# Kernel optimization log

Hardware: AMD Instinct MI355X
Metric: run time of the kernel (lower is better)

The kernel has to match this reference:

```python
import math
import jax, jax.numpy as jnp
from jax import lax

D_MODEL = 1024
BATCH = 8
SEQ = 2048
DEPTH = 2
DEC_BATCH = 128
DEC_SEQ = 1
PAST_LEN = 16384

H_RET = 4
DK_RET = 128
DV_RET = 256
H_GDN = 4
DK_GDN = 128
DV_GDN = 256
CONV_W = 4
H_X = 4
HD_X = 256
N_MEM = 256
D_FF = 2816
CHUNK = 64
ROPE_BASE = 10000.0
EPS = 1e-6

RET_QK = H_RET * DK_RET
RET_V = H_RET * DV_RET
GDN_QK = H_GDN * DK_GDN
GDN_V = H_GDN * DV_GDN
CONV_DIM = 2 * GDN_QK + GDN_V
X_W = H_X * HD_X
_W_IN_SIZES = (RET_QK, RET_QK, RET_V, RET_V, CONV_DIM, GDN_V, H_GDN, H_GDN, X_W, 3 * D_MODEL)
W_IN_DIM = sum(_W_IN_SIZES)
W_IN_SPLITS = tuple(sum(_W_IN_SIZES[:i]) for i in range(1, len(_W_IN_SIZES)))


def rms_norm(x, gain=None):
    xf = x.astype(jnp.float32)
    y = xf * lax.rsqrt(jnp.mean(xf * xf, axis=-1, keepdims=True) + EPS)
    if gain is not None:
        y = y * gain.astype(jnp.float32)
    return y.astype(x.dtype)


def l2_normalize(x):
    return x * lax.rsqrt(jnp.sum(x * x, axis=-1, keepdims=True) + EPS)


def swiglu(x, w_in, w_out):
    gate, up = jnp.split(x @ w_in, 2, axis=-1)
    return (jax.nn.silu(gate) * up) @ w_out


def rotary(x, pos):
    half = x.shape[-1] // 2
    inv_freq = ROPE_BASE ** (-jnp.arange(half, dtype=jnp.float32) / half)
    ang = pos.astype(jnp.float32)[:, None] * inv_freq[None, :]
    cos = jnp.cos(ang)[:, None, :]
    sin = jnp.sin(ang)[:, None, :]
    x1, x2 = x[..., :half], x[..., half:]
    return jnp.concatenate([x1 * cos - x2 * sin, x1 * sin + x2 * cos], axis=-1)


def heads_first(t):
    return jnp.swapaxes(t, 1, 2)


def chunk_decay_scan(q, k, v, g, beta, s0):
    b_, h_, L, dk = q.shape
    dv = v.shape[-1]
    c = min(CHUNK, L)
    n = -(-L // c)
    pad = n * c - L
    if pad:
        q, k, v = (jnp.pad(t, ((0, 0), (0, 0), (0, pad), (0, 0))) for t in (q, k, v))
        g = jnp.pad(g, ((0, 0), (0, 0), (0, pad)))
        if beta is not None:
            beta = jnp.pad(beta, ((0, 0), (0, 0), (0, pad)))
    q, k, v = (t.reshape(b_, h_, n, c, t.shape[-1]) for t in (q, k, v))
    b = jnp.cumsum(g.reshape(b_, h_, n, c), axis=-1)
    causal = jnp.tril(jnp.ones((c, c), dtype=bool))
    decay = jnp.exp(jnp.where(causal, b[..., :, None] - b[..., None, :], -jnp.inf))
    attn = jnp.einsum('bhncd,bhnmd->bhncm', q, k) * decay
    q_dec = q * jnp.exp(b)[..., None]
    k_dec = k * jnp.exp(b[..., -1:] - b)[..., None]
    chunk_decay = jnp.exp(b[..., -1])
    if beta is None:
        xs = (q_dec, k_dec, v, attn, chunk_decay)
    else:
        beta = beta.reshape(b_, h_, n, c)[..., None]
        k_beta = k * beta
        strict = jnp.tril(jnp.ones((c, c), dtype=bool), -1)
        a = jnp.where(strict, jnp.einsum('bhncd,bhnmd->bhncm', k_beta, k) * decay, 0.0)
        rhs = jnp.concatenate([v * beta, k_beta * jnp.exp(b)[..., None]], axis=-1)
        sol = lax.linalg.triangular_solve(a, rhs, left_side=True, lower=True, unit_diagonal=True)
        xs = (q_dec, k_dec, sol[..., :dv], attn, chunk_decay, sol[..., dv:])
    xs = tuple(jnp.moveaxis(t, 2, 0) for t in xs)

    def step(s, inp):
        q_c, k_c, u_c, a_c, d_c = inp[:5]
        v_new = u_c if beta is None else u_c - jnp.einsum('bhcd,bhde->bhce', inp[5], s)
        o_c = jnp.einsum('bhcd,bhde->bhce', q_c, s) + jnp.einsum('bhcm,bhme->bhce', a_c, v_new)
        s = s * d_c[..., None, None] + jnp.einsum('bhcd,bhce->bhde', k_c, v_new)
        return s, o_c

    s_fin, o = lax.scan(step, s0.astype(jnp.float32), xs)
    o = jnp.moveaxis(o, 0, 2).reshape(b_, h_, n * c, dv)[:, :, :L]
    return o, s_fin


def retention_branch(q_raw, k_raw, v_raw, g_raw, pos, s0):
    bsz, L, _ = q_raw.shape
    f32 = jnp.float32
    q = rotary(q_raw.astype(f32).reshape(bsz, L, H_RET, DK_RET), pos)
    k = rotary(k_raw.astype(f32).reshape(bsz, L, H_RET, DK_RET), pos) * DK_RET ** -0.5
    v = v_raw.astype(f32).reshape(bsz, L, H_RET, DV_RET)
    log_gamma = jnp.log1p(-jnp.exp2(-5.0 - jnp.arange(H_RET, dtype=f32)))
    g = jnp.broadcast_to(log_gamma[None, :, None], (bsz, H_RET, L))
    o, s = chunk_decay_scan(heads_first(q), heads_first(k), heads_first(v), g, None, s0)
    o = heads_first(rms_norm(o)).reshape(bsz, L, RET_V)
    return (jax.nn.silu(g_raw.astype(f32)) * o).astype(q_raw.dtype), s


def gated_delta_branch(qkv_raw, z_raw, a_raw, b_raw, conv_buf, conv_w, a_log, dt_bias, norm_w, s0):
    bsz, L, _ = qkv_raw.shape
    f32 = jnp.float32
    full = jnp.concatenate([conv_buf.astype(qkv_raw.dtype), qkv_raw], axis=1)
    conv = sum(full[:, j:j + L] * conv_w[j] for j in range(CONV_W))
    new_buf = full[:, L:]
    qkv = jax.nn.silu(conv.astype(f32))
    q, k, v = jnp.split(qkv, [GDN_QK, 2 * GDN_QK], axis=-1)
    q = l2_normalize(q.reshape(bsz, L, H_GDN, DK_GDN)) * DK_GDN ** -0.5
    k = l2_normalize(k.reshape(bsz, L, H_GDN, DK_GDN))
    v = v.reshape(bsz, L, H_GDN, DV_GDN)
    beta = jax.nn.sigmoid(b_raw.astype(f32))
    g = -jnp.exp(a_log.astype(f32)) * jax.nn.softplus(a_raw.astype(f32) + dt_bias.astype(f32))
    o, s = chunk_decay_scan(heads_first(q), heads_first(k), heads_first(v),
                            jnp.swapaxes(g, 1, 2), jnp.swapaxes(beta, 1, 2), s0)
    o = rms_norm(heads_first(o), norm_w)
    z = z_raw.astype(f32).reshape(bsz, L, H_GDN, DV_GDN)
    o = (o * jax.nn.silu(z)).reshape(bsz, L, GDN_V)
    return o.astype(qkv_raw.dtype), s, new_buf


def memory_attention(q_raw, mem_k, mem_v):
    bsz, L, _ = q_raw.shape
    q = q_raw.reshape(bsz, L, H_X, HD_X)
    s = jnp.einsum('blhd,bmhd->bhlm', q, mem_k.astype(q.dtype)).astype(jnp.float32) * HD_X ** -0.5
    prob = jax.nn.softmax(s, axis=-1).astype(q.dtype)
    o = jnp.einsum('bhlm,bmhd->blhd', prob, mem_v.astype(q.dtype))
    return o.reshape(bsz, L, X_W)


def token_mixing(xn, pos, mem_k, mem_v, s_ret, s_gdn, conv_buf, p):
    bsz, L, _ = xn.shape
    r_q, r_k, r_v, r_g, g_qkv, g_z, g_a, g_b, m_q, gates = jnp.split(xn @ p['w_in'], W_IN_SPLITS, axis=-1)
    o_ret, s_ret = retention_branch(r_q, r_k, r_v, r_g, pos, s_ret)
    o_gdn, s_gdn, conv_buf = gated_delta_branch(g_qkv, g_z, g_a, g_b, conv_buf, p['gdn_conv_w'],
                                                p['gdn_a_log'], p['gdn_dt_bias'], p['gdn_norm'], s_gdn)
    o_mem = memory_attention(m_q, mem_k, mem_v)
    gate = jax.nn.sigmoid(gates.astype(jnp.float32)).astype(xn.dtype).reshape(bsz, L, 3, D_MODEL)
    merged = (gate[:, :, 0] * (o_ret @ p['w_branch_ret'])
              + gate[:, :, 1] * (o_gdn @ p['w_branch_gdn'])
              + gate[:, :, 2] * (o_mem @ p['w_branch_mem']))
    return merged @ p['w_out'], s_ret, s_gdn, conv_buf


def decoder_layer(x, pos, mem_k, mem_v, s_ret, s_gdn, conv_buf, p):
    h = x + 0.5 * rms_norm(swiglu(rms_norm(x, p['n_ffn1_pre']), p['ffn1_w_in'], p['ffn1_w_out']), p['n_ffn1_post'])
    m, s_ret, s_gdn, conv_buf = token_mixing(rms_norm(h, p['n_mix_pre']), pos, mem_k, mem_v,
                                             s_ret, s_gdn, conv_buf, p)
    h = h + rms_norm(m, p['n_mix_post'])
    h = h + 0.5 * rms_norm(swiglu(rms_norm(h, p['n_ffn2_pre']), p['ffn2_w_in'], p['ffn2_w_out']), p['n_ffn2_post'])
    return h, s_ret, s_gdn, conv_buf


def setup_inputs(seed: int = 0) -> dict:
    key = jax.random.key(seed)
    keys = iter(jax.random.split(key, 40))

    def nrm(shape, scale):
        return scale * jax.random.normal(next(keys), shape, jnp.float32)

    def gain(width=D_MODEL):
        return 1.0 + nrm((DEPTH, width), 0.02)

    a_log = jnp.log(jax.random.uniform(next(keys), (DEPTH, H_GDN), jnp.float32, 1.0, 16.0))
    dt = jnp.exp(jax.random.uniform(next(keys), (DEPTH, H_GDN), jnp.float32, math.log(1e-3), math.log(1e-1)))
    dt_bias = dt + jnp.log(-jnp.expm1(-dt))
    return {
        'x_prompt': nrm((BATCH, SEQ, D_MODEL), 1.0),
        'x_sample': nrm((DEC_BATCH, DEC_SEQ, D_MODEL), 1.0),
        'mem_prompt': nrm((BATCH, N_MEM, D_MODEL), 1.0),
        'state_ret': nrm((DEPTH, DEC_BATCH, H_RET, DK_RET, DV_RET), 0.5),
        'state_gdn': nrm((DEPTH, DEC_BATCH, H_GDN, DK_GDN, DV_GDN), 0.5),
        'state_conv': nrm((DEPTH, DEC_BATCH, CONV_W - 1, CONV_DIM), 1.0),
        'cache_mem_k': nrm((DEPTH, DEC_BATCH, N_MEM, H_X, HD_X), 1.0),
        'cache_mem_v': nrm((DEPTH, DEC_BATCH, N_MEM, H_X, HD_X), 1.0),
        'norm_ffn1_pre': gain(),
        'norm_ffn1_post': gain(),
        'ffn1_w_in': nrm((DEPTH, D_MODEL, 2 * D_FF), D_MODEL ** -0.5),
        'ffn1_w_out': nrm((DEPTH, D_FF, D_MODEL), D_FF ** -0.5),
        'norm_mix_pre': gain(),
        'norm_mix_post': gain(),
        'w_in': nrm((DEPTH, D_MODEL, W_IN_DIM), D_MODEL ** -0.5),
        'gdn_conv_w': nrm((DEPTH, CONV_W, CONV_DIM), 0.5),
        'gdn_a_log': a_log,
        'gdn_dt_bias': dt_bias,
        'gdn_norm': gain(DV_GDN),
        'norm_mem': gain(),
        'w_mem_k': nrm((DEPTH, D_MODEL, X_W), D_MODEL ** -0.5),
        'w_mem_v': nrm((DEPTH, D_MODEL, X_W), D_MODEL ** -0.5),
        'w_branch_ret': nrm((DEPTH, RET_V, D_MODEL), RET_V ** -0.5),
        'w_branch_gdn': nrm((DEPTH, GDN_V, D_MODEL), GDN_V ** -0.5),
        'w_branch_mem': nrm((DEPTH, X_W, D_MODEL), X_W ** -0.5),
        'w_out': nrm((DEPTH, D_MODEL, D_MODEL), D_MODEL ** -0.5),
        'norm_ffn2_pre': gain(),
        'norm_ffn2_post': gain(),
        'ffn2_w_in': nrm((DEPTH, D_MODEL, 2 * D_FF), D_MODEL ** -0.5),
        'ffn2_w_out': nrm((DEPTH, D_FF, D_MODEL), D_FF ** -0.5),
    }


def reference(x_prompt, x_sample, mem_prompt, state_ret, state_gdn, state_conv, cache_mem_k, cache_mem_v,
              norm_ffn1_pre, norm_ffn1_post, ffn1_w_in, ffn1_w_out, norm_mix_pre, norm_mix_post, w_in,
              gdn_conv_w, gdn_a_log, gdn_dt_bias, gdn_norm, norm_mem, w_mem_k, w_mem_v,
              w_branch_ret, w_branch_gdn, w_branch_mem, w_out, norm_ffn2_pre, norm_ffn2_post,
              ffn2_w_in, ffn2_w_out):
    f32 = jnp.float32
    dt = x_prompt.dtype
    bp, sp = x_prompt.shape[0], x_prompt.shape[1]
    ss = x_sample.shape[1]
    pos_prompt = jnp.arange(sp)
    pos_sample = PAST_LEN + jnp.arange(ss)
    hp, hs = x_prompt, x_sample
    ret_p, gdn_p, conv_p, mk_p, mv_p, ret_s, gdn_s, conv_s = ([] for _ in range(8))
    for l in range(DEPTH):
        p = dict(n_ffn1_pre=norm_ffn1_pre[l], n_ffn1_post=norm_ffn1_post[l],
                 ffn1_w_in=ffn1_w_in[l], ffn1_w_out=ffn1_w_out[l],
                 n_mix_pre=norm_mix_pre[l], n_mix_post=norm_mix_post[l], w_in=w_in[l],
                 gdn_conv_w=gdn_conv_w[l], gdn_a_log=gdn_a_log[l], gdn_dt_bias=gdn_dt_bias[l],
                 gdn_norm=gdn_norm[l], w_branch_ret=w_branch_ret[l], w_branch_gdn=w_branch_gdn[l],
# ... rest of the reference not shown
```

## Files before the change

kernel.hip:

```cpp
#include <hip/hip_runtime.h>
#include <cstdio>
#include <cstdint>

#define LAS __attribute__((address_space(3)))
#define GAS __attribute__((address_space(1)))
typedef unsigned short bf16_t;
typedef short bf16x8 __attribute__((ext_vector_type(8)));
typedef short bf16x4 __attribute__((ext_vector_type(4)));
typedef float f32x4 __attribute__((ext_vector_type(4)));
typedef float f32x2 __attribute__((ext_vector_type(2)));
typedef unsigned u32x4 __attribute__((ext_vector_type(4)));
typedef unsigned u32x2 __attribute__((ext_vector_type(2)));
typedef __bf16 bf16x2_t __attribute__((ext_vector_type(2)));
typedef GAS unsigned gu32;

constexpr int D = 1024, SEQ = 2048, NB = 8, MP = NB * SEQ, MS = 128, MREAL = MP + MS, MPAD = 16640;
constexpr int DFF = 2816, NFFI = 2 * DFF, NWIN = 10240, WIN_RAW = 10248;
constexpr int NH = 4, DK = 128, DV = 256, CH = 64, NCH = SEQ / CH, NMEM = 256, CONVD = 2048;
constexpr int PC_RQ = 0, PC_RK = 512, PC_RV = 1024, PC_RG = 2048, PC_GQKV = 3072, PC_GZ = 5120, PC_MQ = 6144, PC_GATE = 7168;
constexpr float EPS = 1e-6f;
constexpr int PAST_LEN = 16384;

__device__ __forceinline__ unsigned f2bf(float f) { unsigned u = __builtin_bit_cast(unsigned, f); return (u + 0x7fffu + ((u >> 16) & 1u)) >> 16; }
__device__ __forceinline__ float bf2f(unsigned b) { return __builtin_bit_cast(float, b << 16); }
// ... 531 lines not shown
                u32x2 w; w.x = pk2(o[0] * qd, o[1] * qd); w.y = pk2(o[2] * qd, o[3] * qd); *(u32x2*)(qb + s * 1024 + g0 * 256 + half * 8) = w;
                w.x = pk2(o[4] * qd, o[5] * qd); w.y = pk2(o[6] * qd, o[7] * qd); *(u32x2*)(qb + s * 1024 + (g0 + 1) * 256 + half * 8) = w; }
        }
        const float ksc = 0.08838834764831845f;
#pragma unroll
        for (int e = 0; e < 8; ++e) { const unsigned w1 = k1[e >> 1], w2 = k2[e >> 1]; const float x1 = (e & 1) ? bf2f(w1 >> 16) : bf2f(w1 & 0xffffu), x2 = (e & 1) ? bf2f(w2 >> 16) : bf2f(w2 & 0xffffu);
            kf[i * 132 + d0 + e] = (x1 * cs[e] - x2 * sn[e]) * ksc; kf[i * 132 + 64 + d0 + e] = (x1 * sn[e] + x2 * cs[e]) * ksc; }
    }
#pragma unroll
    for (int r = 0; r < 4; ++r) { const int p = tid + 512 * r, row = p >> 5, c8 = (p & 31) * 8;
        *(LAS u32x4*)(vs + row * 264 + c8) = *(const u32x4*)(F.PROJ() + (size_t)(m0 + row) * NWIN + PC_RV + h * DV + c8); }
    __syncthreads();
    {
        const int d = tid >> 2, i0 = (tid & 3) * 16; unsigned w[8];
#pragma unroll
        for (int r = 0; r < 16; r += 2) { const float v0 = kf[(i0 + r) * 132 + d] * fexp(lg * (float)(63 - (i0 + r))), v1 = kf[(i0 + r + 1) * 132 + d] * fexp(lg * (float)(62 - (i0 + r))); w[r >> 1] = pk2(v0, v1); }
        unsigned char* kb = F.RCH() + (size_t)ci * RCH_BYTES + RCH_KDT + (d >> 4) * 2048 + (d & 15) * 16 + (i0 >> 5) * 1024 + ((i0 & 31) >> 3) * 256;
        *(u32x4*)kb = (u32x4){w[0], w[1], w[2], w[3]}; *(u32x4*)(kb + 256) = (u32x4){w[4], w[5], w[6], w[7]};
    }
    {
        const int e = tid >> 1, i0 = (tid & 1) * 32; unsigned w[16];
#pragma unroll
        for (int r = 0; r < 32; r += 2) w[r >> 1] = (unsigned)vs[(i0 + r) * 264 + e] | ((unsigned)vs[(i0 + r + 1) * 264 + e] << 16);
        unsigned char* vb = F.RVT() + (size_t)ci * 32768 + ((e >> 4) * 2 + (i0 >> 5)) * 1024 + (e & 15) * 16;
#pragma unroll
        for (int q = 0; q < 4; ++q) *(u32x4*)(vb + q * 256) = (u32x4){w[4 * q], w[4 * q + 1], w[4 * q + 2], w[4 * q + 3]};
    }
    {
        const int c = lane & 15, g = lane >> 4;
#pragma unroll
        for (int x = 0; x < 2; ++x) { const int tt = 2 * wv + x, jt = tt >> 2, it = tt & 3;
            f32x4 acc = (f32x4){0.f, 0.f, 0.f, 0.f};
            if (it >= jt) {
#pragma unroll
                for (int s = 0; s < 4; ++s) { const bf16x8 A = lds_frag(kf + (16 * jt + c) * 132, s, g, 1.0f), B = lds_frag(qf + (16 * it + c) * 132, s, g, 1.0f); acc = MFMA16(A, B, acc); }
            }
            const int i = 16 * it + c; float r4[4];
#pragma unroll
            for (int r = 0; r < 4; ++r) { const int j = 16 * jt + 4 * g + r; r4[r] = (i >= j) ? acc[r] * fexp(lg * (float)(i - j)) : 0.f; }
            u32x2 w; w.x = pk2(r4[0], r4[1]); w.y = pk2(r4[2], r4[3]);
            *(u32x2*)(F.RCH() + (size_t)ci * RCH_BYTES + RCH_ATT + (it * 2 + (jt >> 1)) * 1024 + (c + 16 * (2 * (jt & 1) + (g >> 1))) * 16 + (g & 1) * 8) = w; }
    }
    __syncthreads();
}

__device__ __forceinline__ void gdn_prep(const Frame& F, int l, int ci) {
    const int tid = F.tid, lane = F.lane, wv = F.wave;
    const int bh = ci >> 5, n = ci & 31, b = bh >> 2, h = bh & 3, m0 = b * SEQ + n * CH;
    LAS bf16_t* raw = (LAS bf16_t*)F.lds;
    LAS float* qf = (LAS float*)F.lds;
    LAS float* kf = qf + 64 * 132;
    LAS bf16_t* wst = (LAS bf16_t*)F.lds;
    LAS float* Am = (LAS float*)(F.lds + 69888);
    LAS float* sm = (LAS float*)(F.lds + 86272);
    LAS float* bcum = sm; LAS float* beta = sm + 64; LAS float* rq = sm + 128; LAS float* rk = sm + 192; LAS float* eb = sm + 256;
    for (int p = tid; p < 67 * 64; p += 512) { const int row = p >> 6, pc = p & 63, col8 = pc * 8;
        const int sc = (pc < 16) ? PC_GQKV + h * DK + col8 : (pc < 32) ? PC_GQKV + 512 + h * DK + (col8 - 128) : PC_GQKV + 1024 + h * DV + (col8 - 256);
        const int t = n * CH + row - 3; u32x4 v = (u32x4){0u, 0u, 0u, 0u};
        if (t >= 0) v = *(const u32x4*)(F.PROJ() + (size_t)(b * SEQ + t) * NWIN + sc);
        *(LAS u32x4*)(raw + row * 520 + col8) = v; }
    if (wv == 0) { const int m = m0 + lane; const float a = F.AB()[(size_t)m * 8 + h], bb = F.AB()[(size_t)m * 8 + 4 + h];
        const float x = a + F.A->in[17][l * 4 + h]; const float sp = fmaxf(x, 0.f) + log1pf(expf(-fabsf(x)));
        float gg = -expf(F.A->in[16][l * 4 + h]) * sp;
#pragma unroll
        for (int o = 1; o < 64; o <<= 1) { const float t = __shfl_up(gg, o); if (lane >= o) gg += t; }
        bcum[lane] = gg; beta[lane] = 1.f / (1.f + expf(-bb)); eb[lane] = expf(gg); }
    __syncthreads();
    float x[64];
    {   const int col = (tid < 256) ? 256 + tid : (tid < 384) ? 128 + (tid - 256) : tid - 384;
        const int C = (tid < 256) ? 1024 + h * DV + tid : (tid < 384) ? 512 + h * DK + (tid - 256) : h * DK + (tid - 384);
        const float* cw = F.A->in[15] + (size_t)l * 4 * CONVD + C; const float w0 = cw[0], w1 = cw[CONVD], w2 = cw[2 * CONVD], w3 = cw[3 * CONVD];
        float r0 = bf2f(raw[0 * 520 + col]), r1 = bf2f(raw[1 * 520 + col]), r2 = bf2f(raw[2 * 520 + col]);
#pragma unroll
        for (int i = 0; i < 64; ++i) { const float r3 = bf2f(raw[(i + 3) * 520 + col]); x[i] = siluf_(r0 * w0 + r1 * w1 + r2 * w2 + r3 * w3); r0 = r1; r1 = r2; r2 = r3; }
    }
    __syncthreads();
    if (tid >= 256) { LAS float* dst = (tid < 384) ? kf + (tid - 256) : qf + (tid - 384);
#pragma unroll
        for (int i = 0; i < 64; ++i) dst[i * 132] = x[i]; }
    __syncthreads();
    {   const int i = tid >> 3, p = tid & 7; float sq = 0.f, sk = 0.f;
#pragma unroll
        for (int d = 0; d < 16; ++d) { const float a = qf[i * 132 + 16 * p + d], bq = kf[i * 132 + 16 * p + d]; sq += a * a; sk += bq * bq; }
        sq += __shfl_xor(sq, 1); sq += __shfl_xor(sq, 2); sq += __shfl_xor(sq, 4); sk += __shfl_xor(sk, 1); sk += __shfl_xor(sk, 2); sk += __shfl_xor(sk, 4);
        if (p == 0) { rq[i] = 0.08838834764831845f / sqrtf(sq + EPS); rk[i] = 1.f / sqrtf(sk + EPS); } }
    __syncthreads();
    unsigned char* gch = F.GCH() + (size_t)ci * GCH_BYTES;
#pragma unroll
    for (int rep = 0; rep < 2; ++rep) { const int idx = tid + 512 * rep;
        {   const int i = idx >> 4, s = (idx >> 2) & 3, g = idx & 3; const float sc = rq[i] * eb[i];
            const f32x4 lo = *(const LAS f32x4*)(qf + i * 132 + 32 * s + 4 * g), hi = *(const LAS f32x4*)(qf + i * 132 + 32 * s + 16 + 4 * g);
            *(bf16x8*)(gch + GCH_QD + ((i >> 4) * 4 + s) * 1024 + ((i & 15) + 16 * g) * 16) = pack8(lo * sc, hi * sc); }
        {   const int d = idx >> 3, s = (idx >> 2) & 1, g = idx & 3; const float bl = bcum[63]; float v[8];
#pragma unroll
            for (int j = 0; j < 8; ++j) { const int p = 32 * s + 16 * (j >> 2) + 4 * g + (j & 3); v[j] = kf[p * 132 + d] * rk[p] * fexp(bl - bcum[p]); }
            u32x4 w; w.x = pk2(v[0], v[1]); w.y = pk2(v[2], v[3]); w.z = pk2(v[4], v[5]); w.w = pk2(v[6], v[7]);
            *(u32x4*)(gch + GCH_KDT + ((d >> 4) * 2 + s) * 1024 + ((d & 15) + 16 * g) * 16) = w; }
    }
    if (tid == 0) F.GDCH()[ci] = fexp(bcum[63]);
    {
        const int c = lane & 15, g = lane >> 4, jt = wv >> 1;
        bf16x8 A[4];
#pragma unroll
        for (int s = 0; s < 4; ++s) A[s] = lds_frag(kf + (16 * jt + c) * 132, s, g, rk[16 * jt + c]);
#pragma unroll
        for (int xx = 0; xx < 2; ++xx) { const int it = 2 * (wv & 1) + xx, i = 16 * it + c;
            f32x4 aq = (f32x4){0.f, 0.f, 0.f, 0.f}, ak = (f32x4){0.f, 0.f, 0.f, 0.f};
            if (it >= jt) {
#pragma unroll
                for (int s = 0; s < 4; ++s) { const bf16x8 Bq = lds_frag(qf + i * 132, s, g, rq[i]), Bk = lds_frag(kf + i * 132, s, g, rk[i]); aq = MFMA16(A[s], Bq, aq); ak = MFMA16(A[s], Bk, ak); }
            }
            const float bi = bcum[i], be = beta[i]; float ra[4]; f32x4 rm;
#pragma unroll
            for (int r = 0; r < 4; ++r) { const int j = 16 * jt + 4 * g + r; const float dec = fexp(fminf(bi - bcum[j], 0.f));
                ra[r] = (i >= j) ? aq[r] * dec : 0.f; rm[r] = (i > j) ? be * ak[r] * dec : 0.f; }
            u32x2 w; w.x = pk2(ra[0], ra[1]); w.y = pk2(ra[2], ra[3]);
            *(u32x2*)(gch + GCH_ATT + (it * 2 + (jt >> 1)) * 1024 + (c + 16 * g) * 16 + (jt & 1) * 8) = w;
            *(LAS f32x4*)(Am + i * 64 + 16 * jt + 4 * g) = rm; }
    }
    __syncthreads();
    if (tid < 384) {
        int z0; asm volatile("v_mov_b32 %0, 0" : "=v"(z0)); const LAS float* Amz = Am + z0; const LAS float* smz = sm + z0;
        if (tid < 256) {
#pragma unroll
            for (int i = 0; i < 64; ++i) x[i] *= smz[64 + i];
        } else {
#pragma unroll
            for (int i = 0; i < 64; ++i) x[i] *= smz[64 + i] * smz[192 + i] * smz[256 + i];
        }
#pragma unroll
        for (int i = 1; i < 64; ++i) { float s = x[i];
#pragma unroll
            for (int j4 = 0; j4 < (i + 3) / 4; ++j4) { const f32x4 a = *(const LAS f32x4*)(Amz + i * 64 + 4 * j4);
                s -= a.x * x[4 * j4]; if (4 * j4 + 1 < i) s -= a.y * x[4 * j4 + 1]; if (4 * j4 + 2 < i) s -= a.z * x[4 * j4 + 2]; if (4 * j4 + 3 < i) s -= a.w * x[4 * j4 + 3]; }
            x[i] = s; }
        if (tid < 256) { float* dst = F.GUT() + (size_t)ci * 16384 + (tid >> 4) * 1024 + (tid & 15) * 4;
#pragma unroll
            for (int q = 0; q < 16; ++q) *(f32x4*)(dst + (q >> 2) * 256 + (q & 3) * 64) = (f32x4){x[4 * q], x[4 * q + 1], x[4 * q + 2], x[4 * q + 3]}; }
        else { const int d = tid - 256;
#pragma unroll
            for (int i = 0; i < 64; ++i) wst[i * 136 + d] = (bf16_t)f2bf(x[i]); }
    }
    __syncthreads();
#pragma unroll
    for (int rep = 0; rep < 2; ++rep) { const int idx = tid + 512 * rep, i = idx >> 4, s = (idx >> 2) & 3, g = idx & 3;
        const u32x2 lo = *(const LAS u32x2*)(wst + i * 136 + 32 * s + 4 * g), hi = *(const LAS u32x2*)(wst + i * 136 + 32 * s + 16 + 4 * g);
        *(u32x4*)(gch + GCH_W + ((i >> 4) * 4 + s) * 1024 + ((i & 15) + 16 * g) * 16) = (u32x4){lo.x, lo.y, hi.x, hi.y}; }
    __syncthreads();
}

__device__ __forceinline__ void mem_attn_unit(const Frame& F, int l, int u) {
    const int lane = F.lane, wv = F.wave, c = lane & 15, g = lane >> 4;
    const int bh = u >> 4, qb = u & 15, b = bh >> 2, h = bh & 3, mq = b * SEQ + qb * 128 + wv * 16;
    unsigned lo_ = (unsigned)lane * 16u; asm volatile("" : "+v"(lo_));
    bf16x8 Qf[8]; { const unsigned qo = ((unsigned)(mq + c) * NWIN + PC_MQ + h * 256) * 2u;
#pragma unroll
        for (int s = 0; s < 8; ++s) Qf[s] = ldnat(F.PROJ(), qo, s, g); }
    const unsigned char* kf = (const unsigned char*)F.MK() + ((((size_t)l * NB + b) * NH + h) << 17);
    const unsigned char* vf = (const unsigned char*)F.MVT() + ((((size_t)l * NB + b) * NH + h) << 17);
    f32x4 sacc[16];
#pragma unroll
    for (int kt = 0; kt < 16; ++kt) { f32x4 a0 = (f32x4){0.f, 0.f, 0.f, 0.f};
#pragma unroll
        for (int s = 0; s < 8; ++s) { const bf16x8 A = *(const bf16x8*)(kf + (lo_ + (unsigned)(kt * 8 + s) * 1024u)); a0 = MFMA16(A, Qf[s], a0); }
        sacc[kt] = a0; if ((kt & 3) == 3) CBAR(); }
    float mx = -3.0e38f;
#pragma unroll
    for (int kt = 0; kt < 16; ++kt)
#pragma unroll
        for (int r = 0; r < 4; ++r) mx = fmaxf(mx, sacc[kt][r]);
    mx = fmaxf(mx, __shfl_xor(mx, 16)); mx = fmaxf(mx, __shfl_xor(mx, 32));
    float sum = 0.f; const float sc = 0.0625f * 1.4426950408889634f;
#pragma unroll
    for (int kt = 0; kt < 16; ++kt)
#pragma unroll
        for (int r = 0; r < 4; ++r) { const float p = __builtin_amdgcn_exp2f((sacc[kt][r] - mx) * sc); sacc[kt][r] = p; sum += p; }
    sum += __shfl_xor(sum, 16); sum += __shfl_xor(sum, 32);
    const float inv = 1.f / sum;
    bf16x8 Pf[8];
#pragma unroll
    for (int ks = 0; ks < 8; ++ks) Pf[ks] = pack8(sacc[2 * ks], sacc[2 * ks + 1]);
    bf16_t* obase = F.OBR() + 2 * OBR_STRIDE; const unsigned oo = ((unsigned)(mq + c) * D + h * 256 + 4 * g) * 2u;
#pragma unroll
    for (int et = 0; et < 16; ++et) { f32x4 a0 = (f32x4){0.f, 0.f, 0.f, 0.f};
#pragma unroll
        for (int ks = 0; ks < 8; ++ks) { const bf16x8 A = *(const bf16x8*)(vf + (lo_ + (unsigned)(et * 8 + ks) * 1024u)); a0 = MFMA16(A, Pf[ks], a0); }
        u32x2 w; w.x = pk2(a0[0] * inv, a0[1] * inv); w.y = pk2(a0[2] * inv, a0[3] * inv);
        *(u32x2*)((char*)obase + (oo + 32u * et)) = w; if ((et & 3) == 3) CBAR(); }
}

template <bool GDN> __device__ __forceinline__ void scan_bh(const Frame& F, int l, int bh) {
    const int lane = F.lane, wv = F.wave, c = lane & 15, g = lane >> 4, b = bh >> 2, h = bh & 3, e0 = 32 * wv;
    constexpr int CHB = GDN ? GCH_BYTES : RCH_BYTES, NBLK = CHB / 1024, OQD = GDN ? GCH_QD : RCH_QD, OATT = GDN ? GCH_ATT : RCH_ATT, OKDT = GDN ? GCH_KDT : RCH_KDT, LBUF = 57344;
    const unsigned char* chb = (GDN ? F.GCH() : F.RCH()) + (size_t)(bh * 32) * CHB + lane * 16;
    LAS unsigned char* lbuf = F.lds;
    LAS float* ssq = (LAS float*)(F.lds + 2 * LBUF);
    const float lg = log1pf(-exp2f(-5.0f - (float)h)); const float dch_ret = fexp(lg * 64.f);
    f32x4 S[8][2];
#pragma unroll
    for (int t = 0; t < 8; ++t) { S[t][0] = (f32x4){0.f, 0.f, 0.f, 0.f}; S[t][1] = (f32x4){0.f, 0.f, 0.f, 0.f}; }
    const int colg = (GDN ? PC_GZ : PC_RG) + h * DV;
    bf16_t* obr = F.OBR() + (GDN ? OBR_STRIDE : 0); const bf16_t* PROJp = F.PROJ();
    f32x4 gn[2]; gn[0] = (f32x4){1.f, 1.f, 1.f, 1.f}; gn[1] = gn[0];
    if (GDN) { gn[0] = *(const f32x4*)(F.A->in[18] + l * DV + e0 + 4 * g); gn[1] = *(const f32x4*)(F.A->in[18] + l * DV + e0 + 16 + 4 * g); }
#define SCAN_STAGE(n_, bi_) do { _Pragma("unroll") for (int k_ = 0; k_ < (NBLK + 7) / 8; ++k_) { const int kb_ = wv + 8 * k_; if (kb_ < NBLK) \
        __builtin_amdgcn_global_load_lds((const unsigned*)(chb + (size_t)(n_) * CHB + kb_ * 1024), (LAS unsigned*)(lbuf + (bi_) * LBUF + kb_ * 1024), 16, 0, 0); } } while (0)
#define LFRAG(off_) (*(const LAS bf16x8*)(Bq + (off_)))
#define RAW_BAR() do { asm volatile("s_waitcnt lgkmcnt(0)" ::: "memory"); __builtin_amdgcn_s_barrier(); asm volatile("" ::: "memory"); } while (0)
#define LOAD_GATES(dst_, n_) do { unsigned m0o_ = (unsigned)(b * SEQ + (n_) * CH + c); asm volatile("" : "+v"(m0o_)); const unsigned pb_ = (m0o_ * NWIN + colg + e0 + 4 * g) * 2u; \
        _Pragma("unroll") for (int rt_ = 0; rt_ < 4; ++rt_) { dst_[rt_][0] = *(const u32x2*)((const char*)PROJp + (pb_ + (unsigned)(16 * rt_) * NWIN * 2u)); dst_[rt_][1] = *(const u32x2*)((const char*)PROJp + (pb_ + (unsigned)(16 * rt_) * NWIN * 2u + 32u)); } } while (0)
    u32x2 gw[4][2];
    SCAN_STAGE(0, 0);
    LOAD_GATES(gw, 0);
    asm volatile("s_waitcnt vmcnt(0)" ::: "memory"); RAW_BAR();
    for (int n = 0; n < NCH; ++n) {
        unsigned ci = (unsigned)(bh * 32 + n); asm volatile("" : "+v"(ci) :: "memory");
        const int m0 = b * SEQ + n * CH, buf = n & 1;
        const LAS unsigned char* Bq = lbuf + buf * LBUF + lane * 16;
        f32x4 vn[4][2]; bf16x8 Vb[2][2];
        if (GDN) {
            const float* up = F.GUT() + (size_t)(bh * 32 + n) * 16384 + (2 * wv) * 1024 + lane * 4;
#pragma unroll
            for (int rt = 0; rt < 4; ++rt) { vn[rt][0] = *(const f32x4*)(up + rt * 256); vn[rt][1] = *(const f32x4*)(up + 1024 + rt * 256); }
        } else {
            const unsigned char* vp = F.RVT() + (size_t)(bh * 32 + n) * 32768 + (2 * wv) * 2048 + lane * 16;
#pragma unroll
            for (int s = 0; s < 2; ++s) { Vb[s][0] = *(const bf16x8*)(vp + s * 1024); Vb[s][1] = *(const bf16x8*)(vp + 2048 + s * 1024); }
        }
        float dch = dch_ret;
        if (GDN) { unsigned dci = (unsigned)(bh * 32 + n) * 4u + (unsigned)(lane & 0) ; asm volatile("" : "+v"(dci)); dch = *(const float*)((const char*)F.GDCH() + dci); }
        CBAR();
        u32x2 gwn[4][2];
#define ISSUE_NEXT() do { if (n + 1 < NCH) { SCAN_STAGE(n + 1, buf ^ 1); CBAR(); LOAD_GATES(gwn, n + 1); } else { _Pragma("unroll") for (int rt_ = 0; rt_ < 4; ++rt_) { gwn[rt_][0] = gw[rt_][0]; gwn[rt_][1] = gw[rt_][1]; } } CBAR(); } while (0)
        bf16x8 Sb[4][2];
#pragma unroll
        for (int s = 0; s < 4; ++s) { Sb[s][0] = pack8(S[2 * s][0], S[2 * s + 1][0]); Sb[s][1] = pack8(S[2 * s][1], S[2 * s + 1][1]); }
        if (GDN) {
#pragma unroll
            for (int rt = 0; rt < 4; ++rt) { f32x4 p0 = (f32x4){0.f, 0.f, 0.f, 0.f}, p1 = p0;
#pragma unroll
                for (int s = 0; s < 4; ++s) { const bf16x8 A = LFRAG(GCH_W + (rt * 4 + s) * 1024); p0 = MFMA16(A, Sb[s][0], p0); p1 = MFMA16(A, Sb[s][1], p1); }
                vn[rt][0] -= p0; vn[rt][1] -= p1; if (rt & 1) CBAR(); }
#pragma unroll
            for (int s = 0; s < 2; ++s) { Vb[s][0] = pack8(vn[2 * s][0], vn[2 * s + 1][0]); Vb[s][1] = pack8(vn[2 * s][1], vn[2 * s + 1][1]); }
            CBAR();
            ISSUE_NEXT();
        }
        f32x4 OT[4][2];
#pragma unroll
        for (int rt = 0; rt < 4; ++rt) { f32x4 o0 = (f32x4){0.f, 0.f, 0.f, 0.f}, o1 = o0;
#pragma unroll
            for (int s = 0; s < 4; ++s) { const bf16x8 Bf = LFRAG(OQD + (rt * 4 + s) * 1024); o0 = MFMA16(Sb[s][0], Bf, o0); o1 = MFMA16(Sb[s][1], Bf, o1); }
            OT[rt][0] = o0; OT[rt][1] = o1; if (rt & 1) CBAR(); }
#pragma unroll
        for (int rt = 0; rt < 4; ++rt) { f32x4 o0 = OT[rt][0], o1 = OT[rt][1];
#pragma unroll
            for (int s = 0; s < 2; ++s) { const bf16x8 Bf = LFRAG(OATT + (rt * 2 + s) * 1024); o0 = MFMA16(Vb[s][0], Bf, o0); o1 = MFMA16(Vb[s][1], Bf, o1); }
            OT[rt][0] = o0; OT[rt][1] = o1; }
        CBAR();
        if (!GDN) ISSUE_NEXT();
#undef ISSUE_NEXT
#pragma unroll
        for (int t = 0; t < 8; ++t) { f32x4 s0 = S[t][0] * dch, s1 = S[t][1] * dch;
#pragma unroll
            for (int s = 0; s < 2; ++s) { const bf16x8 A = LFRAG(OKDT + (t * 2 + s) * 1024); s0 = MFMA16(A, Vb[s][0], s0); s1 = MFMA16(A, Vb[s][1], s1); }
            S[t][0] = s0; S[t][1] = s1; if ((t & 3) == 3) CBAR(); }
#pragma unroll
        for (int rt = 0; rt < 4; ++rt) { float q = 0.f;
#pragma unroll
            for (int r = 0; r < 4; ++r) q += OT[rt][0][r] * OT[rt][0][r] + OT[rt][1][r] * OT[rt][1][r];
            q += __shfl_xor(q, 16); q += __shfl_xor(q, 32);
            if (g == 0) ssq[(buf * 8 + wv) * 64 + 16 * rt + c] = q; }
        RAW_BAR();
        {   unsigned m0o = (unsigned)(m0 + c); asm volatile("" : "+v"(m0o));
            const unsigned ob = (m0o * D + h * DV + e0 + 4 * g) * 2u;
#pragma unroll
            for (int rt = 0; rt < 4; ++rt) { float tot = 0.f;
#pragma unroll
                for (int w = 0; w < 8; ++w) tot += ssq[(buf * 8 + w) * 64 + 16 * rt + c];
                const float rstd = 1.f / sqrtf(tot * (1.f / DV) + EPS);
#pragma unroll
                for (int cb = 0; cb < 2; ++cb) { const u32x2 gq = gw[rt][cb]; const f32x4 o = OT[rt][cb] * rstd;
                    const float r0 = o[0] * siluf_(bf2f(gq.x & 0xffffu)) * gn[cb][0], r1 = o[1] * siluf_(bf2f(gq.x >> 16)) * gn[cb][1], r2 = o[2] * siluf_(bf2f(gq.y & 0xffffu)) * gn[cb][2], r3 = o[3] * siluf_(bf2f(gq.y >> 16)) * gn[cb][3];
                    u32x2 w2; w2.x = pk2(r0, r1); w2.y = pk2(r2, r3);
                    *(u32x2*)((char*)obr + (ob + (unsigned)(16 * rt) * D * 2u + 32u * cb)) = w2; } } }
#pragma unroll
        for (int rt = 0; rt < 4; ++rt) { gw[rt][0] = gwn[rt][0]; gw[rt][1] = gwn[rt][1]; }
        asm volatile("s_waitcnt vmcnt(8)" ::: "memory"); RAW_BAR();
    }
#undef RAW_BAR
#undef LOAD_GATES
#undef SCAN_STAGE
#undef LFRAG
    float* so = F.out + (GDN ? O_SGP : O_SRP) + ((size_t)(l * NB + b) * NH + h) * (size_t)(DK * DV);
    unsigned sbo = (unsigned)((4 * g) * DV + e0 + c) * 4u; asm volatile("" : "+v"(sbo));
#pragma unroll
    for (int t = 0; t < 8; ++t)
#pragma unroll
        for (int cb = 0; cb < 2; ++cb)
#pragma unroll
            for (int r = 0; r < 4; ++r) *(float*)((char*)so + (sbo + (unsigned)((16 * t + r) * DV + 16 * cb) * 4u)) = S[t][cb][r];
}

template <bool GDN> __device__ __forceinline__ void sample_step(const Frame& F, int l, int item) {
    const int tid = F.tid, lane = F.lane, wv = F.wave, s = item >> 2, h = item & 3; const size_t m = (size_t)(MP + s);
    LAS float* qv = (LAS float*)F.lds;
    LAS float* kv = qv + 128;
    LAS float* vv = qv + 256;
    LAS float* sc = qv + 512;
    LAS float* partq = qv + 1024;
    LAS float* partk = partq + 2048;
    float dec, beta_ = 1.f;
    if (GDN) {
        const int C = (tid < 256) ? 1024 + h * DV + tid : (tid < 384) ? 512 + h * DK + (tid - 256) : h * DK + (tid - 384);
        const float* cbp = F.A->in[5] + ((size_t)(l * MS + s) * 3) * CONVD + C; const float* cw = F.A->in[15] + (size_t)l * 4 * CONVD + C;
        const float c0 = cbp[0], c1 = cbp[CONVD], c2 = cbp[2 * CONVD], rw = bf2f(F.PROJ()[m * NWIN + PC_GQKV + C]);
        const float val = siluf_(c0 * cw[0] + c1 * cw[CONVD] + c2 * cw[2 * CONVD] + rw * cw[3 * CONVD]);
        float* cvo = F.out + O_CVS + ((size_t)(l * MS + s) * 3) * CONVD + C; cvo[0] = c1; cvo[CONVD] = c2; cvo[2 * CONVD] = rw;
        if (tid < 256) vv[tid] = val; else if (tid < 384) kv[tid - 256] = val; else qv[tid - 384] = val;
        __syncthreads();
        if (wv < 2) { LAS float* p = (wv == 0) ? qv : kv; const float a = p[lane], bq = p[lane + 64]; const float ss = wave_sum(a * a + bq * bq);
            if (lane == 0) sc[wv] = (wv == 0) ? 0.08838834764831845f / sqrtf(ss + EPS) : 1.f / sqrtf(ss + EPS); }
        __syncthreads();
        const float rq = sc[0], rk = sc[1];
        __syncthreads();
        if (tid < 128) { qv[tid] *= rq; kv[tid] *= rk; }
        const float a = F.AB()[m * 8 + h], bb = F.AB()[m * 8 + 4 + h]; const float x = a + F.A->in[17][l * 4 + h]; const float sp = fmaxf(x, 0.f) + log1pf(expf(-fabsf(x)));
        dec = expf(-expf(F.A->in[16][l * 4 + h]) * sp); beta_ = 1.f / (1.f + expf(-bb));
    } else {
        if (tid < 64) { const int d = tid; const bf16_t* qrow = F.PROJ() + m * NWIN + PC_RQ + h * DK; const bf16_t* krow = F.PROJ() + m * NWIN + PC_RK + h * DK;
            const float cs = F.COS()[2048 * 64 + d], sn = F.SIN()[2048 * 64 + d]; const float q1 = bf2f(qrow[d]), q2 = bf2f(qrow[d + 64]), k1 = bf2f(krow[d]), k2 = bf2f(krow[d + 64]);
            qv[d] = q1 * cs - q2 * sn; qv[d + 64] = q1 * sn + q2 * cs; kv[d] = (k1 * cs - k2 * sn) * 0.08838834764831845f; kv[d + 64] = (k1 * sn + k2 * cs) * 0.08838834764831845f; }
        else if (tid < 320) vv[tid - 64] = bf2f(F.PROJ()[m * NWIN + PC_RV + h * DV + (tid - 64)]);
        dec = 1.f - exp2f(-5.0f - (float)h);
    }
    __syncthreads();
    float qk = 0.f;
#pragma unroll 8
    for (int d = 0; d < 128; ++d) qk += qv[d] * kv[d];
    const int e4 = lane * 4, dq = wv;
    const size_t sofs = ((size_t)(l * MS + s) * NH + h) * (size_t)(DK * DV);
// ... 264 lines not shown
```

Baseline: 4.257 ms.

## Stage memory-attention K/V through an LDS ring with async global-to-LDS loads

```diff
diff --git a/kernel.hip b/kernel.hip
--- a/kernel.hip
+++ b/kernel.hip
@@ -707,41 +707,61 @@
 __device__ __forceinline__ void mem_attn_unit(const Frame& F, int l, int u) {
     const int lane = F.lane, wv = F.wave, c = lane & 15, g = lane >> 4;
     const int bh = u >> 4, qb = u & 15, b = bh >> 2, h = bh & 3, mq = b * SEQ + qb * 128 + wv * 16;
-    unsigned lo_ = (unsigned)lane * 16u; asm volatile("" : "+v"(lo_));
     bf16x8 Qf[8]; { const unsigned qo = ((unsigned)(mq + c) * NWIN + PC_MQ + h * 256) * 2u;
 #pragma unroll
         for (int s = 0; s < 8; ++s) Qf[s] = ldnat(F.PROJ(), qo, s, g); }
-    const unsigned char* kf = (const unsigned char*)F.MK() + ((((size_t)l * NB + b) * NH + h) << 17);
-    const unsigned char* vf = (const unsigned char*)F.MVT() + ((((size_t)l * NB + b) * NH + h) << 17);
-    f32x4 sacc[16];
-#pragma unroll
-    for (int kt = 0; kt < 16; ++kt) { f32x4 a0 = (f32x4){0.f, 0.f, 0.f, 0.f};
-#pragma unroll
-        for (int s = 0; s < 8; ++s) { const bf16x8 A = *(const bf16x8*)(kf + (lo_ + (unsigned)(kt * 8 + s) * 1024u)); a0 = MFMA16(A, Qf[s], a0); }
-        sacc[kt] = a0; if ((kt & 3) == 3) CBAR(); }
-    float mx = -3.0e38f;
-#pragma unroll
-    for (int kt = 0; kt < 16; ++kt)
-#pragma unroll
-        for (int r = 0; r < 4; ++r) mx = fmaxf(mx, sacc[kt][r]);
-    mx = fmaxf(mx, __shfl_xor(mx, 16)); mx = fmaxf(mx, __shfl_xor(mx, 32));
-    float sum = 0.f; const float sc = 0.0625f * 1.4426950408889634f;
-#pragma unroll
-    for (int kt = 0; kt < 16; ++kt)
-#pragma unroll
-        for (int r = 0; r < 4; ++r) { const float p = __builtin_amdgcn_exp2f((sacc[kt][r] - mx) * sc); sacc[kt][r] = p; sum += p; }
-    sum += __shfl_xor(sum, 16); sum += __shfl_xor(sum, 32);
-    const float inv = 1.f / sum;
-    bf16x8 Pf[8];
-#pragma unroll
-    for (int ks = 0; ks < 8; ++ks) Pf[ks] = pack8(sacc[2 * ks], sacc[2 * ks + 1]);
+    asm volatile("s_waitcnt vmcnt(0)" ::: "memory");
+    const unsigned char* kf = (const unsigned char*)F.MK() + ((((size_t)l * NB + b) * NH + h) << 17) + lane * 16;
+    const unsigned char* vf = (const unsigned char*)F.MVT() + ((((size_t)l * NB + b) * NH + h) << 17) + lane * 16;
+    LAS unsigned char* ring = F.lds;
+#define ATT_DMA(ch_) do { const unsigned char* src_ = ((ch_) < 4 ? kf + (ch_) * 32768 : vf + ((ch_) - 4) * 32768); LAS unsigned char* dst_ = ring + ((ch_) % 3) * 32768; \
+        _Pragma("unroll") for (int k_ = 0; k_ < 4; ++k_) __builtin_amdgcn_global_load_lds((const unsigned*)(src_ + (wv + 8 * k_) * 1024), (LAS unsigned*)(dst_ + (wv + 8 * k_) * 1024), 16, 0, 0); } while (0)
+#define ATT_WAIT(n_) do { if ((n_) == 4) asm volatile("s_waitcnt vmcnt(4)" ::: "memory"); else if ((n_) == 8) asm volatile("s_waitcnt vmcnt(8)" ::: "memory"); else asm volatile("s_waitcnt vmcnt(12)" ::: "memory"); \
+        __builtin_amdgcn_s_barrier(); asm volatile("" ::: "memory"); } while (0)
+    ATT_DMA(0); ATT_DMA(1);
+    f32x4 sacc[16]; bf16x8 Pf[8]; float inv = 1.f;
     bf16_t* obase = F.OBR() + 2 * OBR_STRIDE; const unsigned oo = ((unsigned)(mq + c) * D + h * 256 + 4 * g) * 2u;
 #pragma unroll
-    for (int et = 0; et < 16; ++et) { f32x4 a0 = (f32x4){0.f, 0.f, 0.f, 0.f};
-#pragma unroll
-        for (int ks = 0; ks < 8; ++ks) { const bf16x8 A = *(const bf16x8*)(vf + (lo_ + (unsigned)(et * 8 + ks) * 1024u)); a0 = MFMA16(A, Pf[ks], a0); }
-        u32x2 w; w.x = pk2(a0[0] * inv, a0[1] * inv); w.y = pk2(a0[2] * inv, a0[3] * inv);
-        *(u32x2*)((char*)obase + (oo + 32u * et)) = w; if ((et & 3) == 3) CBAR(); }
+    for (int ch = 0; ch < 8; ++ch) {
+        ATT_WAIT((ch + 1 < 8 ? 4 : 0) + (ch - 1 >= 4 ? 4 : 0) + (ch - 2 >= 4 ? 4 : 0));
+        if (ch + 2 < 8) ATT_DMA(ch + 2);
+        const LAS unsigned char* Bq = ring + (ch % 3) * 32768 + lane * 16;
+        if (ch < 4) {
+#pragma unroll
+            for (int k4 = 0; k4 < 4; ++k4) { f32x4 a0 = (f32x4){0.f, 0.f, 0.f, 0.f};
+#pragma unroll
+                for (int s = 0; s < 8; ++s) a0 = MFMA16(*(const LAS bf16x8*)(Bq + (k4 * 8 + s) * 1024), Qf[s], a0);
+                sacc[4 * ch + k4] = a0; }
+            if (ch == 3) {
+                float mx = -3.0e38f;
+#pragma unroll
+                for (int kt = 0; kt < 16; ++kt)
+#pragma unroll
+                    for (int r = 0; r < 4; ++r) mx = fmaxf(mx, sacc[kt][r]);
+                mx = fmaxf(mx, __shfl_xor(mx, 16)); mx = fmaxf(mx, __shfl_xor(mx, 32));
+                float sum = 0.f; const float sc = 0.0625f * 1.4426950408889634f;
+#pragma unroll
+                for (int kt = 0; kt < 16; ++kt)
+#pragma unroll
+                    for (int r = 0; r < 4; ++r) { const float p = __builtin_amdgcn_exp2f((sacc[kt][r] - mx) * sc); sacc[kt][r] = p; sum += p; }
+                sum += __shfl_xor(sum, 16); sum += __shfl_xor(sum, 32);
+                inv = 1.f / sum;
+#pragma unroll
+                for (int ks = 0; ks < 8; ++ks) Pf[ks] = pack8(sacc[2 * ks], sacc[2 * ks + 1]);
+            }
+        } else {
+#pragma unroll
+            for (int e4 = 0; e4 < 4; ++e4) { f32x4 a0 = (f32x4){0.f, 0.f, 0.f, 0.f}; const int et = 4 * (ch - 4) + e4;
+#pragma unroll
+                for (int ks = 0; ks < 8; ++ks) a0 = MFMA16(*(const LAS bf16x8*)(Bq + (e4 * 8 + ks) * 1024), Pf[ks], a0);
+                u32x2 w; w.x = pk2(a0[0] * inv, a0[1] * inv); w.y = pk2(a0[2] * inv, a0[3] * inv);
+                *(u32x2*)((char*)obase + (oo + 32u * et)) = w; }
+        }
+        asm volatile("" ::: "memory");
+    }
+    asm volatile("s_waitcnt lgkmcnt(0)" ::: "memory"); __builtin_amdgcn_s_barrier(); asm volatile("" ::: "memory");
+#undef ATT_DMA
+#undef ATT_WAIT
 }
 
 template <bool GDN> __device__ __forceinline__ void scan_bh(const Frame& F, int l, int bh) {
```

Result: faster. 4.043 ms (-5.0%).
